# Kernel tuning notes

Hardware: AMD Instinct MI355X
Metric: run time of the kernel (lower is better)

Reference implementation:

```python
import math
import jax
import jax.numpy as jnp
from jax import lax
import numpy as np

D_MODEL = 1024
BATCH = 4
SEQ = 4096
DEPTH = 2

GRID_W = 64

NA_HEADS = 8
NA_HEAD_DIM = 64
NA_WIN_ROWS = 8
NA_WIN_COLS = 16
NA_QBLOCK = 16
NA_KBLOCK = NA_QBLOCK + NA_WIN_COLS
WIDTH_A = NA_HEADS * NA_HEAD_DIM

GLA_HEADS = 4
GLA_DK = 64
GLA_DV = 128
GLA_RANK = 16
GLA_GATE_NORM = 16.0
WIDTH_B = GLA_HEADS * GLA_DV

HGRN_HEADS = 4
HGRN_DIM = 128
WIDTH_C = HGRN_HEADS * HGRN_DIM

SSD_HEADS = 8
SSD_HEAD_DIM = 64
SSD_GROUPS = 2
SSD_STATE = 128
SSD_CONV = 4
SSD_CHUNK = 64
WIDTH_D = SSD_HEADS * SSD_HEAD_DIM
SSD_CONV_CH = WIDTH_D + 2 * SSD_GROUPS * SSD_STATE
CONV_PAD = (SSD_CONV // 2, (SSD_CONV - 1) // 2)

REC_CHUNK = 16

N_EVEN = (DEPTH + 1) // 2
N_ODD = DEPTH // 2
EVEN_SPLITS = (WIDTH_A, WIDTH_A, WIDTH_A, WIDTH_A, GLA_HEADS * GLA_DK, GLA_HEADS * GLA_DK, WIDTH_B, WIDTH_B, GLA_RANK, GLA_RANK)
ODD_SPLITS = (WIDTH_C, WIDTH_C, WIDTH_C, WIDTH_C, WIDTH_C, WIDTH_D, SSD_CONV_CH, SSD_HEADS, SSD_HEADS)
EVEN_IN = 4 * WIDTH_A + 2 * GLA_HEADS * GLA_DK + 2 * WIDTH_B + 2 * GLA_RANK
ODD_IN = 5 * WIDTH_C + WIDTH_D + SSD_CONV_CH + 2 * SSD_HEADS

DEEPNORM_ALPHA = (2 * DEPTH) ** 0.25
DEEPNORM_BETA = (8 * DEPTH) ** -0.25
LN_EPS = 1e-5
RMS_EPS = 1e-6


def split_cols(t, sizes):
    idx = np.cumsum(np.array(sizes))[:-1].tolist()
    return jnp.split(t, idx, axis=-1)


def layer_norm(x, g, b):
    xf = x.astype(jnp.float32)
    mu = jnp.mean(xf, -1, keepdims=True)
    var = jnp.mean(jnp.square(xf - mu), -1, keepdims=True)
    return ((xf - mu) * lax.rsqrt(var + LN_EPS) * g + b).astype(x.dtype)


def rms_norm(x, g):
    xf = x.astype(jnp.float32)
    return xf * lax.rsqrt(jnp.mean(jnp.square(xf), -1, keepdims=True) + RMS_EPS) * g.astype(jnp.float32)


def neighbourhood_attention(q, k, v, rpb):
    bsz, seq, heads, dh = q.shape
    rows = seq // GRID_W
    kr = min(NA_WIN_ROWS, rows)
    ncb = GRID_W // NA_QBLOCK
    r = jnp.arange(rows)
    row_start = jnp.clip(r - kr // 2, 0, rows - kr)
    key_rows = row_start[:, None] + jnp.arange(kr)[None, :]
    blk_start = jnp.clip(jnp.arange(ncb) * NA_QBLOCK - NA_WIN_COLS // 2, 0, GRID_W - NA_KBLOCK)
    key_cols = blk_start[:, None] + jnp.arange(NA_KBLOCK)[None, :]
    q_cols = (jnp.arange(ncb) * NA_QBLOCK)[:, None] + jnp.arange(NA_QBLOCK)[None, :]
    col_start = jnp.clip(q_cols - NA_WIN_COLS // 2, 0, GRID_W - NA_WIN_COLS)
    kc = key_cols[:, None, :]
    cs = col_start[:, :, None]
    col_ok = (kc >= cs) & (kc < cs + NA_WIN_COLS)
    nk = kr * NA_KBLOCK
    valid = jnp.broadcast_to(col_ok[:, :, None, :], (ncb, NA_QBLOCK, kr, NA_KBLOCK)).reshape(ncb, NA_QBLOCK, nk)
    dr_idx = key_rows - r[:, None] + NA_WIN_ROWS - 1
    dc_idx = jnp.clip(kc - q_cols[:, :, None], 1 - NA_WIN_COLS, NA_WIN_COLS - 1) + NA_WIN_COLS - 1
    bias = rpb[:, dr_idx[:, None, None, :, None], dc_idx[None, :, :, None, :]]
    bias = bias.reshape(heads, rows, ncb, NA_QBLOCK, nk).transpose(1, 2, 0, 3, 4).astype(jnp.float32)
    k_grid = k.reshape(bsz, rows, GRID_W, heads, dh)
    v_grid = v.reshape(bsz, rows, GRID_W, heads, dh)
    g_r = key_rows[:, None, :, None]
    g_c = key_cols[None, :, None, :]
    kg = k_grid[:, g_r, g_c].reshape(bsz, rows, ncb, nk, heads, dh)
    vg = v_grid[:, g_r, g_c].reshape(bsz, rows, ncb, nk, heads, dh)
    qb = q.reshape(bsz, rows, ncb, NA_QBLOCK, heads, dh)
    s = jnp.einsum('brnqhd,brnkhd->brnhqk', qb, kg).astype(jnp.float32) * (dh ** -0.5) + bias[None]
    s = jnp.where(valid[None, None, :, None], s, -jnp.inf)
    p = jax.nn.softmax(s, axis=-1).astype(v.dtype)
    o = jnp.einsum('brnhqk,brnkhd->brnqhd', p, vg)
    return o.reshape(bsz, seq, heads, dh)


def chunked_gated_recurrence(q, k, v, log_f):
    bsz, heads, seq, kd = q.shape
    vd = v.shape[-1]
    n = seq // REC_CHUNK
    q, k, log_f = [t.astype(jnp.float32).reshape(bsz, heads, n, REC_CHUNK, kd) for t in (q, k, log_f)]
    v = v.astype(jnp.float32).reshape(bsz, heads, n, REC_CHUNK, vd)
    b = jnp.cumsum(log_f, axis=3)
    mask = jnp.tril(jnp.ones((REC_CHUNK, REC_CHUNK), dtype=bool))
    diff = b[:, :, :, :, None, :] - b[:, :, :, None, :, :]
    decay_ij = jnp.exp(jnp.where(mask[:, :, None], diff, -jnp.inf))
    attn = jnp.einsum('bhnik,bhnjk,bhnijk->bhnij', q, k, decay_ij)
    o = jnp.einsum('bhnij,bhnjv->bhniv', attn, v)
    b_last = b[:, :, :, -1:, :]
    u = jnp.einsum('bhnjk,bhnjv->bhnkv', k * jnp.exp(b_last - b), v)
    chunk_decay = jnp.exp(b_last[:, :, :, 0, :])

    def step(s, inp):
        d, u_n = inp
        return d[..., None] * s + u_n, s

    s0 = jnp.zeros((bsz, heads, kd, vd), jnp.float32)
    _, s_prev = lax.scan(step, s0, (jnp.moveaxis(chunk_decay, 2, 0), jnp.moveaxis(u, 2, 0)))
    s_prev = jnp.moveaxis(s_prev, 0, 2)
    o = o + jnp.einsum('bhnik,bhnkv->bhniv', q * jnp.exp(b), s_prev)
    return o.reshape(bsz, heads, seq, vd)


def bidir_gated_recurrence(q, v, k_fwd, lf_fwd, k_bwd, lf_bwd):
    rev = lambda t: jnp.flip(t, axis=2)
    fwd = chunked_gated_recurrence(q, k_fwd, v, lf_fwd)
    bwd = rev(chunked_gated_recurrence(rev(q), rev(k_bwd), rev(v), rev(lf_bwd)))
    return fwd + bwd


def ssd_chunked(x, a, bm, cm):
    bsz, seq, heads, hp = x.shape
    groups, ns = bm.shape[2], bm.shape[3]
    rep = heads // groups
    n = seq // SSD_CHUNK
    x = x.astype(jnp.float32).reshape(bsz, n, SSD_CHUNK, groups, rep, hp)
    a = a.astype(jnp.float32).reshape(bsz, n, SSD_CHUNK, groups, rep).transpose(0, 3, 4, 1, 2)
    bm = bm.astype(jnp.float32).reshape(bsz, n, SSD_CHUNK, groups, ns)
    cm = cm.astype(jnp.float32).reshape(bsz, n, SSD_CHUNK, groups, ns)
    a_cum = jnp.cumsum(a, axis=-1)
    mask = jnp.tril(jnp.ones((SSD_CHUNK, SSD_CHUNK), dtype=bool))
    seg = jnp.exp(jnp.where(mask, a_cum[..., :, None] - a_cum[..., None, :], -jnp.inf))
    cb = jnp.einsum('bnigs,bnjgs->bgnij', cm, bm)
    y = jnp.einsum('bgnij,bgrnij,bnjgrp->bnigrp', cb, seg, x)
    decay_states = jnp.exp(a_cum[..., -1:] - a_cum)
    states = jnp.einsum('bnjgs,bgrnj,bnjgrp->bngrps', bm, decay_states, x)
    chunk_decay = jnp.exp(a_cum[..., -1])

    def step(s, inp):
        d, st = inp
        return d[..., None, None] * s + st, s

    s0 = jnp.zeros((bsz, groups, rep, hp, ns), jnp.float32)
    _, s_prev = lax.scan(step, s0, (jnp.moveaxis(chunk_decay, 3, 0), jnp.moveaxis(states, 1, 0)))
    s_prev = jnp.moveaxis(s_prev, 0, 1)
    y = y + jnp.einsum('bnigs,bgrni,bngrps->bnigrp', cm, jnp.exp(a_cum), s_prev)
    return y.reshape(bsz, seq, heads, hp)


def even_mixer(h, w_in, rpb, gla_w_up, gla_b, gla_norm_g, w_out):
    bsz, seq, _ = h.shape
    aq, ak, av, ag, bq, bk, bv, bg, lr_f, lr_b = split_cols(h @ w_in, EVEN_SPLITS)

    def heads(t, nh):
        return t.reshape(bsz, seq, nh, -1)

    def bhld(t, nh):
        return heads(t, nh).transpose(0, 2, 1, 3)

    ya = neighbourhood_attention(heads(aq, NA_HEADS), heads(ak, NA_HEADS), heads(av, NA_HEADS), rpb)
    ya = ya.reshape(bsz, seq, WIDTH_A) * jax.nn.silu(ag)

    def log_gate(lr, d):
        z = (lr @ gla_w_up[d] + gla_b[d]).astype(jnp.float32)
        return bhld(jax.nn.log_sigmoid(z) / GLA_GATE_NORM, GLA_HEADS)

    qb = bhld(bq, GLA_HEADS) * (GLA_DK ** -0.5)
    kb = bhld(bk, GLA_HEADS)
    ob = bidir_gated_recurrence(qb, bhld(bv, GLA_HEADS), kb, log_gate(lr_f, 0), kb, log_gate(lr_b, 1))
    ob = rms_norm(ob, gla_norm_g).transpose(0, 2, 1, 3).reshape(bsz, seq, WIDTH_B)
    yb = ob.astype(h.dtype) * jax.nn.silu(bg)
    return jnp.concatenate([ya, yb], axis=-1) @ w_out


def odd_mixer(h, w_in, lb, hgrn_norm_g, conv_w, conv_b, dt_bias, a_log, d_skip, ssm_norm_g, w_out):
    bsz, seq, _ = h.shape
    cq, cf_f, cf_b, ci, cg, dz, dxbc, dt_f, dt_b = split_cols(h @ w_in, ODD_SPLITS)

    def bhld(t, nh):
        return t.reshape(bsz, seq, nh, -1).transpose(0, 2, 1, 3)

    log_lb = jnp.log(lb)
    log_ub = jnp.log1p(-lb)

    def forget(z):
        z = z.astype(jnp.float32)
        log_f = jnp.logaddexp(log_lb, log_ub + jax.nn.log_sigmoid(z))
        k = (1.0 - lb) * jax.nn.sigmoid(-z)
        return bhld(k, HGRN_HEADS), bhld(log_f, HGRN_HEADS)

    k_f, lf_f = forget(cf_f)
    k_b, lf_b = forget(cf_b)
    qc = bhld(cq, HGRN_HEADS) * (HGRN_DIM ** -0.5)
    oc = bidir_gated_recurrence(qc, bhld(ci, HGRN_HEADS), k_f, lf_f, k_b, lf_b)
    oc = rms_norm(oc, hgrn_norm_g).transpose(0, 2, 1, 3).reshape(bsz, seq, WIDTH_C)
    yc = oc.astype(h.dtype) * jax.nn.silu(cg)

    xbc = lax.conv_general_dilated(dxbc, conv_w[:, None, :], (1,), [CONV_PAD],
                                   dimension_numbers=('NWC', 'WIO', 'NWC'),
                                   feature_group_count=SSD_CONV_CH)
    xbc = jax.nn.silu(xbc + conv_b)
    xs, bm, cm = split_cols(xbc, (WIDTH_D, SSD_GROUPS * SSD_STATE, SSD_GROUPS * SSD_STATE))
    xs = xs.reshape(bsz, seq, SSD_HEADS, SSD_HEAD_DIM).astype(jnp.float32)
    bm = bm.reshape(bsz, seq, SSD_GROUPS, SSD_STATE)
    cm = cm.reshape(bsz, seq, SSD_GROUPS, SSD_STATE)

    def dir_inputs(dt_raw, d):
        dt = jax.nn.softplus(dt_raw.astype(jnp.float32) + dt_bias[d].astype(jnp.float32))
        return xs * dt[..., None], dt * (-jnp.exp(a_log[d].astype(jnp.float32)))

    x_fw, a_fw = dir_inputs(dt_f, 0)
    x_bw, a_bw = dir_inputs(dt_b, 1)
    rev = lambda t: jnp.flip(t, axis=1)
    y = (ssd_chunked(x_fw, a_fw, bm, cm)
         + rev(ssd_chunked(rev(x_bw), rev(a_bw), rev(bm), rev(cm)))
# ... rest of the reference not shown
```

## Files before the change

### kernel.hip

```cpp
#include <hip/hip_runtime.h>
#include <hip/hip_cooperative_groups.h>
#include <cstdio>
namespace cg = cooperative_groups;

typedef unsigned short bf16;
using bf16x8 = __attribute__((ext_vector_type(8))) short;
using f32x4 = __attribute__((ext_vector_type(4))) float;

#define M_TOK 16384
#define DM 1024
#define SEQ 4096
#define EVEN_N 3616
#define EVEN_NP 3712
#define ODD_N 4112
#define ODD_NP 4224
#define ALPHA 1.4142135623730951f

#define WS_MOD 0ull
#define WS_LB (WS_MOD + 98304ull)
#define WS_WEI (WS_LB + 2048ull)
#define WS_WEO (WS_WEI + 3712ull * 2048)
#define WS_WOI (WS_WEO + 1024ull * 2048)
#define WS_WOO (WS_WOI + 4224ull * 2048)
#define WS_H (WS_WOO + 1024ull * 2048)
#define WS_PROJ (WS_H + 16384ull * 2048)
#define WS_O (WS_PROJ + 16384ull * 4112 * 2)
#define WS_ST WS_O
#define WS_DEC (WS_O + 2ull * 16384 * 512 * 4)
#define WS_SSQ (WS_DEC + 2ull * 16 * 64 * 128 * 4)
#define WS_BAR (WS_SSQ + 2ull * 16384 * 4)
#define WS_END (WS_BAR + 16384ull)

struct P {
  const float *x, *c, *ada_w, *ada_b, *ln_g, *ln_b, *e_w_in, *e_rpb, *gla_w_up, *gla_b, *gla_g, *e_w_out;
  const float *o_w_in, *hgrn_lb, *hgrn_g, *conv_w, *conv_b, *dt_bias, *a_log, *d_skip, *ssm_g, *o_w_out;
  float* out;
  unsigned char* ws;
};

__device__ __forceinline__ bf16 f2bf(float f) {
  unsigned u = __float_as_uint(f);
  u += 0x7fffu + ((u >> 16) & 1u);
  return (bf16)(u >> 16);
}
__device__ __forceinline__ float bf2f(bf16 h) { return __uint_as_float(((unsigned)h) << 16); }
__device__ __forceinline__ float silu_f(float v) { return v / (1.f + __expf(-v)); }
__device__ __forceinline__ float sigmoid_f(float v) { return 1.f / (1.f + __expf(-v)); }
__device__ __forceinline__ float log_sigmoid_f(float z) { return fminf(z, 0.f) - log1pf(__expf(-fabsf(z))); }
__device__ __forceinline__ float softplus_f(float z) { return fmaxf(z, 0.f) + log1pf(__expf(-fabsf(z))); }
__device__ __forceinline__ float wave_sum(float v) {
#pragma unroll
  for (int o = 32; o > 0; o >>= 1) v += __shfl_xor(v, o, 64);
  return v;
}

__device__ __forceinline__ void transpose_item(const float* __restrict__ src, int N, bf16* __restrict__ dst, int li, unsigned char* smem) {
  float* tile = (float*)smem;
  const int tid = threadIdx.x;
  const int kt = li & 15, ntile = li >> 4;
#pragma unroll
  for (int i = 0; i < 16; ++i) {
    int row = i * 4 + (tid >> 6), col = tid & 63;
    int n = ntile * 64 + col;
    float v = (n < N) ? src[(size_t)(kt * 64 + row) * N + n] : 0.f;
    tile[row * 65 + col] = v;
  }
  __syncthreads();
#pragma unroll
  for (int i = 0; i < 16; ++i) {
    int r = i * 4 + (tid >> 6), cc = tid & 63;
    dst[(size_t)(ntile * 64 + r) * 1024 + kt * 64 + cc] = f2bf(tile[cc * 65 + r]);
  }
}

__device__ __forceinline__ void mod_item(const P& p, int idx, unsigned char* smem) {
  float* cond = (float*)smem;
  float* red = cond + 4096;
  const int tid = threadIdx.x;
  const int l = idx / 192, nc = idx % 192;
  for (int e = tid; e < 4096; e += 256) cond[e] = silu_f(p.c[e]);
  __syncthreads();
// ... 26 lines not shown
    else if (it < T1) transpose_item(p.e_w_out, 1024, (bf16*)(p.ws + WS_WEO), it - T0, smem);
    else if (it < T2) transpose_item(p.o_w_in, ODD_N, (bf16*)(p.ws + WS_WOI), it - T1, smem);
    else if (it < T3) transpose_item(p.o_w_out, 1024, (bf16*)(p.ws + WS_WOO), it - T2, smem);
    else {
      float* lbv = (float*)(p.ws + WS_LB);
      for (int j = threadIdx.x; j < 512; j += 256) {
        float a = p.hgrn_lb[j], bb = p.hgrn_lb[512 + j];
        lbv[j] = 1.f / (1.f + __expf(a - bb));
      }
    }
    __syncthreads();
  }
}

__device__ __forceinline__ void phase_h0(const P& p) {
  const float* mod = (const float*)(p.ws + WS_MOD);
  bf16* hb = (bf16*)(p.ws + WS_H);
  const size_t total = (size_t)M_TOK * 128;
  for (size_t i = (size_t)blockIdx.x * 256 + threadIdx.x; i < total; i += (size_t)gridDim.x * 256) {
    int m = (int)(i >> 7), n = (int)(i & 127) * 8, b = m >> 12;
    const float4* xp = (const float4*)(p.x + (size_t)m * 1024 + n);
    const float4* sh = (const float4*)(mod + (size_t)b * 3072 + n);
    const float4* sc = (const float4*)(mod + (size_t)b * 3072 + 1024 + n);
    float4 x0 = xp[0], x1 = xp[1], s0 = sh[0], s1 = sh[1], c0 = sc[0], c1 = sc[1];
    uint4 o;
    o.x = (unsigned)f2bf(x0.x * (1.f + c0.x) + s0.x) | ((unsigned)f2bf(x0.y * (1.f + c0.y) + s0.y) << 16);
    o.y = (unsigned)f2bf(x0.z * (1.f + c0.z) + s0.z) | ((unsigned)f2bf(x0.w * (1.f + c0.w) + s0.w) << 16);
    o.z = (unsigned)f2bf(x1.x * (1.f + c1.x) + s1.x) | ((unsigned)f2bf(x1.y * (1.f + c1.y) + s1.y) << 16);
    o.w = (unsigned)f2bf(x1.z * (1.f + c1.z) + s1.z) | ((unsigned)f2bf(x1.w * (1.f + c1.w) + s1.w) << 16);
    *(uint4*)(hb + (size_t)m * 1024 + n) = o;
  }
}

#define LSTR 72
using u32x4 = __attribute__((ext_vector_type(4))) unsigned;
__device__ __forceinline__ u32x4 gload16_asm(const void* ptr) {
  u32x4 r;
  asm volatile("global_load_dwordx4 %0, %1, off" : "=v"(r) : "v"(ptr));
  return r;
}
template <int EPI>
__device__ __forceinline__ void gemm_tile(const bf16* __restrict__ A, const bf16* __restrict__ Bt, int m0, int n0,
                                          unsigned char* smem, bf16* __restrict__ C, int ldc, int nreal,
                                          const float* __restrict__ X, float* __restrict__ R, const float* __restrict__ gate) {
  bf16* As = (bf16*)smem;
  bf16* Bs = As + 2 * 128 * LSTR;
  const int tid = threadIdx.x, lane = tid & 63, wave = tid >> 6;
  const int wm = wave >> 1, wn = wave & 1;
  f32x4 acc[4][4];
#pragma unroll
  for (int i = 0; i < 4; ++i)
#pragma unroll
    for (int j = 0; j < 4; ++j) acc[i][j] = (f32x4){0.f, 0.f, 0.f, 0.f};
  u32x4 ra[4], rb[4];
  const int lrow = tid >> 3, lkc = tid & 7;
  const bf16* Ag = A + (size_t)(m0 + lrow) * 1024 + lkc * 8;
  const bf16* Bg = Bt + (size_t)(n0 + lrow) * 1024 + lkc * 8;
#pragma unroll
  for (int i = 0; i < 4; ++i) {
    ra[i] = *(const u32x4*)(Ag + (size_t)i * 32 * 1024);
    rb[i] = *(const u32x4*)(Bg + (size_t)i * 32 * 1024);
  }
#pragma unroll
  for (int i = 0; i < 4; ++i) {
    *(u32x4*)(As + (lrow + i * 32) * LSTR + lkc * 8) = ra[i];
    *(u32x4*)(Bs + (lrow + i * 32) * LSTR + lkc * 8) = rb[i];
  }
  __syncthreads();
  for (int kt = 0; kt < 16; ++kt) {
    const int buf = kt & 1;
    {
      const int kn = (kt + 1 < 16) ? kt + 1 : kt;
#pragma unroll
      for (int i = 0; i < 4; ++i) {
        ra[i] = gload16_asm(Ag + (size_t)i * 32 * 1024 + kn * 64);
        rb[i] = gload16_asm(Bg + (size_t)i * 32 * 1024 + kn * 64);
      }
    }
    const bf16* Ab = As + buf * 128 * LSTR;
    const bf16* Bb = Bs + buf * 128 * LSTR;
#pragma unroll
    for (int s = 0; s < 2; ++s) {
      bf16x8 wf[4], xf[4];
#pragma unroll
      for (int i = 0; i < 4; ++i) {
        wf[i] = *(const bf16x8*)(Bb + (wn * 64 + i * 16 + (lane & 15)) * LSTR + s * 32 + (lane >> 4) * 8);
        xf[i] = *(const bf16x8*)(Ab + (wm * 64 + i * 16 + (lane & 15)) * LSTR + s * 32 + (lane >> 4) * 8);
      }
#pragma unroll
      for (int i = 0; i < 4; ++i)
#pragma unroll
        for (int j = 0; j < 4; ++j) acc[i][j] = __builtin_amdgcn_mfma_f32_16x16x32_bf16(wf[i], xf[j], acc[i][j], 0, 0, 0);
    }
    asm volatile("s_waitcnt vmcnt(0)"
                 : "+v"(ra[0]), "+v"(ra[1]), "+v"(ra[2]), "+v"(ra[3]), "+v"(rb[0]), "+v"(rb[1]), "+v"(rb[2]), "+v"(rb[3])
                 :
                 : "memory");
    {
      bf16* Aw = As + (buf ^ 1) * 128 * LSTR;
      bf16* Bw = Bs + (buf ^ 1) * 128 * LSTR;
#pragma unroll
      for (int i = 0; i < 4; ++i) {
        *(u32x4*)(Aw + (lrow + i * 32) * LSTR + lkc * 8) = ra[i];
        *(u32x4*)(Bw + (lrow + i * 32) * LSTR + lkc * 8) = rb[i];
      }
    }
    __syncthreads();
  }
#pragma unroll
  for (int i = 0; i < 4; ++i) {
    const int n = n0 + wn * 64 + i * 16 + (lane >> 4) * 4;
#pragma unroll
    for (int j = 0; j < 4; ++j) {
      const int m = m0 + wm * 64 + j * 16 + (lane & 15);
      f32x4 a = acc[i][j];
      if (EPI == 0) {
        if (n < nreal) {
          uint2 o;
          o.x = (unsigned)f2bf(a[0]) | ((unsigned)f2bf(a[1]) << 16);
          o.y = (unsigned)f2bf(a[2]) | ((unsigned)f2bf(a[3]) << 16);
          *(uint2*)(C + (size_t)m * ldc + n) = o;
        }
      } else {
        const int b = m >> 12;
        float4 xv = *(const float4*)(X + (size_t)m * 1024 + n);
        float4 g = *(const float4*)(gate + (size_t)b * 3072 + n);
        float4 o;
        o.x = ALPHA * xv.x + g.x * a[0];
        o.y = ALPHA * xv.y + g.y * a[1];
        o.z = ALPHA * xv.z + g.z * a[2];
        o.w = ALPHA * xv.w + g.w * a[3];
        *(float4*)(R + (size_t)m * 1024 + n) = o;
      }
    }
  }
}

template <int EPI>
// ... 161 lines not shown
  __device__ __forceinline__ void init(const P& p, int d_, int h, int k) {
    d = d_; ch = h * K + k;
    if (MODE == 0) {
#pragma unroll
      for (int r = 0; r < 16; ++r) w[r] = p.gla_w_up[(d * 16 + r) * 256 + ch];
      bias = p.gla_b[d * 256 + ch];
      lb = 0.f;
    } else {
      lb = ((const float*)(p.ws + WS_LB))[ch];
      bias = 0.f;
    }
  }
  __device__ __forceinline__ void eval_vals(bf16 a, bf16 bz, const bf16* lr, float& g, float& kval, float& qval) const {
    if (MODE == 0) {
      uint4 u0 = *(const uint4*)(lr);
      uint4 u1 = *(const uint4*)(lr + 8);
      float z = bias;
      z += w[0] * __uint_as_float(u0.x << 16) + w[1] * __uint_as_float(u0.x & 0xffff0000u);
      z += w[2] * __uint_as_float(u0.y << 16) + w[3] * __uint_as_float(u0.y & 0xffff0000u);
      z += w[4] * __uint_as_float(u0.z << 16) + w[5] * __uint_as_float(u0.z & 0xffff0000u);
      z += w[6] * __uint_as_float(u0.w << 16) + w[7] * __uint_as_float(u0.w & 0xffff0000u);
      z += w[8] * __uint_as_float(u1.x << 16) + w[9] * __uint_as_float(u1.x & 0xffff0000u);
      z += w[10] * __uint_as_float(u1.y << 16) + w[11] * __uint_as_float(u1.y & 0xffff0000u);
      z += w[12] * __uint_as_float(u1.z << 16) + w[13] * __uint_as_float(u1.z & 0xffff0000u);
      z += w[14] * __uint_as_float(u1.w << 16) + w[15] * __uint_as_float(u1.w & 0xffff0000u);
      g = log_sigmoid_f(z) * (1.f / 16.f);
      kval = bf2f(bz);
      qval = bf2f(a) * 0.125f;
    } else {
      const float z = bf2f(bz);
      const float e = __expf(-z);
      const float sg = 1.f / (1.f + e);
      kval = (1.f - lb) * e * sg;
      g = log1pf(-kval);
      qval = bf2f(a) * 0.08838834764831845f;
    }
  }
  __device__ __forceinline__ void eval(const bf16* row, float& g, float& kval, float& qval) const {
    if (MODE == 0) {
      uint4 u0 = *(const uint4*)(row + 3584 + d * 16);
      uint4 u1 = *(const uint4*)(row + 3584 + d * 16 + 8);
      float z = bias;
      z += w[0] * __uint_as_float(u0.x << 16) + w[1] * __uint_as_float(u0.x & 0xffff0000u);
      z += w[2] * __uint_as_float(u0.y << 16) + w[3] * __uint_as_float(u0.y & 0xffff0000u);
      z += w[4] * __uint_as_float(u0.z << 16) + w[5] * __uint_as_float(u0.z & 0xffff0000u);
      z += w[6] * __uint_as_float(u0.w << 16) + w[7] * __uint_as_float(u0.w & 0xffff0000u);
      z += w[8] * __uint_as_float(u1.x << 16) + w[9] * __uint_as_float(u1.x & 0xffff0000u);
      z += w[10] * __uint_as_float(u1.y << 16) + w[11] * __uint_as_float(u1.y & 0xffff0000u);
      z += w[12] * __uint_as_float(u1.z << 16) + w[13] * __uint_as_float(u1.z & 0xffff0000u);
      z += w[14] * __uint_as_float(u1.w << 16) + w[15] * __uint_as_float(u1.w & 0xffff0000u);
      g = log_sigmoid_f(z) * (1.f / 16.f);
      kval = bf2f(row[2304 + ch]);
      qval = bf2f(row[2048 + ch]) * 0.125f;
    } else {
      const float z = bf2f(row[512 + d * 512 + ch]);
      const float e = __expf(-z);
      const float sg = 1.f / (1.f + e);
      kval = (1.f - lb) * e * sg;
      g = log1pf(-kval);
      qval = bf2f(row[ch]) * 0.08838834764831845f;
    }
  }
};

template <int MODE>
__device__ __forceinline__ void stage_vt(const bf16* proj, int h, bf16* VT) {
  constexpr int LDP = MODE == 0 ? EVEN_N : ODD_N;
  constexpr int VOFF = MODE == 0 ? 2560 : 1536;
  const int j = threadIdx.x & 63, cgp = threadIdx.x >> 6;
#pragma unroll
  for (int cc = 0; cc < 4; ++cc) {
    const int c = cgp * 4 + cc;
    uint4 u = *(const uint4*)(proj + (size_t)j * LDP + VOFF + h * 128 + c * 8);
    bf16* dst = VT + (c * 8) * 72 + j;
    dst[0 * 72] = (bf16)(u.x & 0xffffu); dst[1 * 72] = (bf16)(u.x >> 16);
    dst[2 * 72] = (bf16)(u.y & 0xffffu); dst[3 * 72] = (bf16)(u.y >> 16);
    dst[4 * 72] = (bf16)(u.z & 0xffffu); dst[5 * 72] = (bf16)(u.z >> 16);
    dst[6 * 72] = (bf16)(u.w & 0xffffu); dst[7 * 72] = (bf16)(u.w >> 16);
  }
}

__device__ __forceinline__ uint2 pack4(f32x4 a) {
  uint2 o;
  o.x = (unsigned)f2bf(a[0]) | ((unsigned)f2bf(a[1]) << 16);
  o.y = (unsigned)f2bf(a[2]) | ((unsigned)f2bf(a[3]) << 16);
  return o;
}

template <int K, int MODE>
__device__ __forceinline__ void rec_pass1_item(const P& p, int item, unsigned char* smem) {
  constexpr int LDP = MODE == 0 ? EVEN_N : ODD_N;
  const int h = item & 3, blk = (item >> 2) & 63, b = item >> 8;
// ... 105 lines not shown
        st3 = dc[q].w * st3 + __uint_as_float(u[q].y & 0xffff0000u);
      }
    }
  }
}

template <int K, int MODE>
__device__ __forceinline__ void rec_pass3_item(const P& p, int item, unsigned char* smem) {
  constexpr int LDP = MODE == 0 ? EVEN_N : ODD_N;
  constexpr int KS = K + 8;
  constexpr int GOFF = MODE == 0 ? 3072 : 2048;
  constexpr int YOFF = MODE == 0 ? 512 : 0;
  const int h = item & 3, blk = (item >> 2) & 63, b = item >> 8;
  bf16* QI = (bf16*)smem;
  bf16* KI = QI + 64 * KS;
  bf16* VT = KI + 64 * KS;
  bf16* AI = VT + 128 * 72;
  float* CV = (float*)(AI + 64 * 72);
  float* SSQ = CV + K;
  bf16* LRB = (bf16*)(SSQ + 256);
  const bf16* proj = (const bf16*)(p.ws + WS_PROJ) + (size_t)(b * 4096 + blk * 64) * LDP;
  const bf16* ST = (const bf16*)(p.ws + WS_ST);
  bf16* yb = (bf16*)(p.ws + WS_H);
  const int tid = threadIdx.x, lane = tid & 63, wave = tid >> 6;
  stage_vt<MODE>(proj, h, VT);
  f32x4 o[2][4];
#pragma unroll
  for (int vv = 0; vv < 2; ++vv)
#pragma unroll
    for (int it = 0; it < 4; ++it) o[vv][it] = (f32x4){0.f, 0.f, 0.f, 0.f};
#pragma unroll 1
  for (int d = 0; d < 2; ++d) {
    if (d) __syncthreads();
    {
      constexpr int QOFF = MODE == 0 ? 2048 : 0;
      const int zoff = MODE == 0 ? 2304 : 512 + d * 512;
#pragma unroll
      for (int i = 0; i < K / 32; ++i) {
        const int c = i * 256 + tid;
        const int ch = c % (K / 8), j = c / (K / 8);
        *(uint4*)(QI + j * KS + ch * 8) = *(const uint4*)(proj + (size_t)j * LDP + QOFF + h * K + ch * 8);
        *(uint4*)(KI + j * KS + ch * 8) = *(const uint4*)(proj + (size_t)j * LDP + zoff + h * K + ch * 8);
      }
      if (MODE == 0 && tid < 128) {
        const int ch = tid & 1, j = tid >> 1;
        *(uint4*)(LRB + j * 16 + ch * 8) = *(const uint4*)(proj + (size_t)j * LDP + 3584 + d * 16 + ch * 8);
      }
    }
    __syncthreads();
    if (tid < 2 * K) {
      const int k = tid % K, half = tid / K;
      GateC<K, MODE> gc;
      gc.init(p, d, h, k);
      float run = 0.f;
      if (half) {
#pragma unroll 4
        for (int i = 32; i < 64; ++i) {
          const int j = d ? 63 - i : i;
          float g, kv, qv;
          gc.eval_vals(QI[j * KS + k], KI[j * KS + k], LRB + j * 16, g, kv, qv);
          run += g;
          QI[j * KS + k] = f2bf(qv * __expf(run));
          KI[j * KS + k] = f2bf(kv * __expf(-run));
        }
      } else {
#pragma unroll 4
// ... 18 lines not shown
        bf16x8 qf = *(const bf16x8*)(QI + (wave * 16 + (lane & 15)) * KS + ks * 32 + (lane >> 4) * 8);
#pragma unroll
        for (int jt = 0; jt < 4; ++jt) {
          bf16x8 kf = *(const bf16x8*)(KI + (jt * 16 + (lane & 15)) * KS + ks * 32 + (lane >> 4) * 8);
          a[jt] = __builtin_amdgcn_mfma_f32_16x16x32_bf16(kf, qf, a[jt], 0, 0, 0);
        }
      }
      const int i = wave * 16 + (lane & 15);
#pragma unroll
      for (int jt = 0; jt < 4; ++jt) {
        const int j0 = jt * 16 + (lane >> 4) * 4;
        f32x4 m;
#pragma unroll
        for (int r = 0; r < 4; ++r) {
          const int j = j0 + r;
          const bool valid = d ? (j >= i) : (j <= i);
          m[r] = valid ? a[jt][r] : 0.f;
        }
        *(uint2*)(AI + i * 72 + j0) = pack4(m);
      }
    }
    __syncthreads();
#pragma unroll
    for (int ks = 0; ks < 2; ++ks) {
      bf16x8 vf0 = *(const bf16x8*)(VT + ((wave * 2 + 0) * 16 + (lane & 15)) * 72 + ks * 32 + (lane >> 4) * 8);
      bf16x8 vf1 = *(const bf16x8*)(VT + ((wave * 2 + 1) * 16 + (lane & 15)) * 72 + ks * 32 + (lane >> 4) * 8);
#pragma unroll
      for (int it = 0; it < 4; ++it) {
        bf16x8 af = *(const bf16x8*)(AI + (it * 16 + (lane & 15)) * 72 + ks * 32 + (lane >> 4) * 8);
        o[0][it] = __builtin_amdgcn_mfma_f32_16x16x32_bf16(vf0, af, o[0][it], 0, 0, 0);
        o[1][it] = __builtin_amdgcn_mfma_f32_16x16x32_bf16(vf1, af, o[1][it], 0, 0, 0);
      }
    }
    const bf16* stb = ST + (size_t)((((d * 4 + b) * 4 + h) * 64 + blk)) * 128 * K;
#pragma unroll
    for (int ks = 0; ks < K / 32; ++ks) {
      const int kk = ks * 32 + (lane >> 4) * 8;
      float4 c0 = *(const float4*)(CV + kk), c1 = *(const float4*)(CV + kk + 4);
      bf16x8 sf[2];
#pragma unroll
      for (int vv = 0; vv < 2; ++vv) {
        uint4 u = *(const uint4*)(stb + (size_t)((wave * 2 + vv) * 16 + (lane & 15)) * K + kk);
        uint4 w;
        w.x = (unsigned)f2bf(__uint_as_float(u.x << 16) * c0.x) | ((unsigned)f2bf(__uint_as_float(u.x & 0xffff0000u) * c0.y) << 16);
        w.y = (unsigned)f2bf(__uint_as_float(u.y << 16) * c0.z) | ((unsigned)f2bf(__uint_as_float(u.y & 0xffff0000u) * c0.w) << 16);
        w.z = (unsigned)f2bf(__uint_as_float(u.z << 16) * c1.x) | ((unsigned)f2bf(__uint_as_float(u.z & 0xffff0000u) * c1.y) << 16);
        w.w = (unsigned)f2bf(__uint_as_float(u.w << 16) * c1.z) | ((unsigned)f2bf(__uint_as_float(u.w & 0xffff0000u) * c1.w) << 16);
        sf[vv] = *(bf16x8*)&w;
      }
#pragma unroll
      for (int it = 0; it < 4; ++it) {
        bf16x8 qf = *(const bf16x8*)(QI + (it * 16 + (lane & 15)) * KS + kk);
        o[0][it] = __builtin_amdgcn_mfma_f32_16x16x32_bf16(sf[0], qf, o[0][it], 0, 0, 0);
        o[1][it] = __builtin_amdgcn_mfma_f32_16x16x32_bf16(sf[1], qf, o[1][it], 0, 0, 0);
      }
    }
  }
  {
    float ss[4];
#pragma unroll
    for (int it = 0; it < 4; ++it) {
      float s = 0.f;
#pragma unroll
      for (int vv = 0; vv < 2; ++vv)
#pragma unroll
        for (int r = 0; r < 4; ++r) s += o[vv][it][r] * o[vv][it][r];
      s += __shfl_xor(s, 16, 64);
      s += __shfl_xor(s, 32, 64);
      ss[it] = s;
    }
    if (lane < 16) {
#pragma unroll
      for (int it = 0; it < 4; ++it) SSQ[wave * 64 + it * 16 + lane] = ss[it];
    }
    __syncthreads();
// ... 194 lines not shown
  }
  __syncthreads();
  f32x4 gt[4];
#pragma unroll
  for (int jt = 0; jt < 4; ++jt) gt[jt] = (f32x4){0.f, 0.f, 0.f, 0.f};
#pragma unroll
  for (int ks = 0; ks < 4; ++ks) {
    bf16x8 cf = *(const bf16x8*)(CI + (wave * 16 + (lane & 15)) * 136 + ks * 32 + (lane >> 4) * 8);
#pragma unroll
    for (int jt = 0; jt < 4; ++jt) {
      bf16x8 bfv = *(const bf16x8*)(BI + (jt * 16 + (lane & 15)) * 136 + ks * 32 + (lane >> 4) * 8);
      gt[jt] = __builtin_amdgcn_mfma_f32_16x16x32_bf16(bfv, cf, gt[jt], 0, 0, 0);
    }
  }
  __syncthreads();
  float ssq_acc[4] = {0.f, 0.f, 0.f, 0.f};
#pragma unroll 1
  for (int rp = 0; rp < 4; ++rp) {
    const int head = g * 4 + rp;
#pragma unroll 1
    for (int q = 0; q < 2; ++q) {
      const int cc = wave * 2 + q;
      float v8[8];
      conv8(p, projb, t, head * 64 + cc * 8, v8);
#pragma unroll
      for (int e = 0; e < 8; ++e) XT[(cc * 8 + e) * 72 + lane] = f2bf(v8[e]);
    }
    f32x4 o[4];
#pragma unroll
    for (int it = 0; it < 4; ++it) o[it] = (f32x4){0.f, 0.f, 0.f, 0.f};
#pragma unroll 1
    for (int dir = 0; dir < 2; ++dir) {
      const int c = dir * 4 + rp;
      {
        const int i = wave * 16 + (lane & 15);
        const float aci = ACUM[c * 64 + i];
#pragma unroll
        for (int jt = 0; jt < 4; ++jt) {
          const int j0 = jt * 16 + (lane >> 4) * 4;
          f32x4 m;
#pragma unroll
          for (int r = 0; r < 4; ++r) {
            const int j = j0 + r;
            const bool valid = dir ? (j >= i) : (j <= i);
            const float arg = fminf(aci - ACUM[c * 64 + j], 0.f);
            m[r] = valid ? gt[jt][r] * __expf(arg) * DTV[c * 64 + j] : 0.f;
          }
          *(uint2*)(AI + i * 72 + j0) = pack4(m);
        }
      }
      __syncthreads();
#pragma unroll
      for (int ks = 0; ks < 2; ++ks) {
        bf16x8 xf = *(const bf16x8*)(XT + (wave * 16 + (lane & 15)) * 72 + ks * 32 + (lane >> 4) * 8);
#pragma unroll
        for (int it = 0; it < 4; ++it) {
          bf16x8 af = *(const bf16x8*)(AI + (it * 16 + (lane & 15)) * 72 + ks * 32 + (lane >> 4) * 8);
          o[it] = __builtin_amdgcn_mfma_f32_16x16x32_bf16(xf, af, o[it], 0, 0, 0);
        }
      }
      f32x4 tI[4];
#pragma unroll
      for (int it = 0; it < 4; ++it) tI[it] = (f32x4){0.f, 0.f, 0.f, 0.f};
      const bf16* stb = ST + (size_t)(((dir * 4 + b) * 8 + head) * 64 + blk) * 8192;
#pragma unroll
      for (int ks = 0; ks < 4; ++ks) {
        bf16x8 sf = *(const bf16x8*)(stb + (size_t)(wave * 16 + (lane & 15)) * 128 + ks * 32 + (lane >> 4) * 8);
#pragma unroll
        for (int it = 0; it < 4; ++it) {
          bf16x8 cf = *(const bf16x8*)(CI + (it * 16 + (lane & 15)) * 136 + ks * 32 + (lane >> 4) * 8);
          tI[it] = __builtin_amdgcn_mfma_f32_16x16x32_bf16(sf, cf, tI[it], 0, 0, 0);
        }
      }
#pragma unroll
      for (int it = 0; it < 4; ++it) {
        const float ea = __expf(ACUM[c * 64 + it * 16 + (lane & 15)]);
#pragma unroll
        for (int r = 0; r < 4; ++r) o[it][r] += ea * tI[it][r];
      }
      __syncthreads();
    }
    {
      const float dsk = p.d_skip[head];
      const int p0 = wave * 16 + (lane >> 4) * 4;
      float4 gg = *(const float4*)(p.ssm_g + head * 64 + p0);
#pragma unroll
      for (int it = 0; it < 4; ++it) {
        const int i = it * 16 + (lane & 15);
        const size_t tok = (size_t)b * 4096 + blk * 64 + i;
        uint2 zu = *(const uint2*)(projb + (size_t)(blk * 64 + i) * ODD_N + 2560 + head * 64 + p0);
        f32x4 y;
        y[0] = (o[it][0] + dsk * bf2f(XT[(p0 + 0) * 72 + i])) * silu_f(__uint_as_float(zu.x << 16));
        y[1] = (o[it][1] + dsk * bf2f(XT[(p0 + 1) * 72 + i])) * silu_f(__uint_as_float(zu.x & 0xffff0000u));
        y[2] = (o[it][2] + dsk * bf2f(XT[(p0 + 2) * 72 + i])) * silu_f(__uint_as_float(zu.y << 16));
        y[3] = (o[it][3] + dsk * bf2f(XT[(p0 + 3) * 72 + i])) * silu_f(__uint_as_float(zu.y & 0xffff0000u));
        ssq_acc[it] += y[0] * y[0] + y[1] * y[1] + y[2] * y[2] + y[3] * y[3];
        y[0] *= gg.x; y[1] *= gg.y; y[2] *= gg.z; y[3] *= gg.w;
        *(uint2*)(yb + tok * 1024 + 512 + head * 64 + p0) = pack4(y);
      }
    }
// ... 73 lines not shown
    unsigned nloc = b.st[0], nx = b.st[1];
    if (nloc == 0u) { xcd_barrier_complete(bar, b.x, nloc, nx); b.st[0] = nloc; b.st[1] = nx; }
    const unsigned old = xb_add(&bar[XB_XSUB(b.x)], 1u);
    const unsigned gen = old / nloc;
    if (old + 1u == (gen + 1u) * nloc) {
      __builtin_amdgcn_fence(__ATOMIC_RELEASE, "agent");
      asm volatile("s_waitcnt vmcnt(0)" ::: "memory");
      const unsigned og = xb_add(&bar[XB_TOP], 1u);
      const unsigned tg = og / nx;
      if (og + 1u == (tg + 1u) * nx) xb_add(&bar[XB_TOPGEN], 1u);
      else XB_SPIN(xb_ld(&bar[XB_TOPGEN]) == tg, bar);
      __builtin_amdgcn_fence(__ATOMIC_ACQUIRE, "agent");
      xb_add(&bar[XB_XGEN(b.x)], 1u);
      asm volatile("s_waitcnt vmcnt(0)" ::: "memory");
    } else {
      XB_SPIN(xb_ld(&bar[XB_XGEN(b.x)]) == gen, bar);
      __builtin_amdgcn_fence(__ATOMIC_ACQUIRE, "agent");
      asm volatile("s_waitcnt vmcnt(0)" ::: "memory");
    }
  }
  __syncthreads();
}

#define NPHASE 18
#ifndef REPG
#define REPG 1
#endif
#ifndef REPN
#define REPN 1
#endif
#ifndef REP3
#define REP3 1
#endif
__global__ void __launch_bounds__(256, 2) mega(P p, int ph_lo, int ph_hi) {
  __shared__ __align__(16) unsigned char smem[73728 + 16];
  cg::grid_group grid = cg::this_grid();
  if (ph_lo < 0) grid.sync();
  if (threadIdx.x == 0) *(uint4*)(smem + 73728) = make_uint4(0u, 0u, 0u, 0u);
  __syncthreads();
  XcdBarrier xb = xcd_barrier_post((unsigned*)(p.ws + WS_BAR), (volatile LAS unsigned*)(smem + 73728));
  const float* mod = (const float*)(p.ws + WS_MOD);
#define IN(k) (ph_lo <= (k) && (k) < ph_hi)
#define SYNC(k) if (IN(k) && (k) + 1 < ph_hi) xcd_barrier(xb);
  if (IN(0)) phase_setup(p, smem);
  SYNC(0)
  if (IN(1)) phase_h0(p);
  SYNC(1)
  if (IN(2)) for (int rep = 0; rep < REPG; ++rep)
    phase_gemm<0>((const bf16*)(p.ws + WS_H), (const bf16*)(p.ws + WS_WEI), EVEN_NP / 128, smem,
                  (bf16*)(p.ws + WS_PROJ), EVEN_N, EVEN_N, nullptr, nullptr, nullptr);
  SYNC(2)
  if (IN(3)) {
    for (int it = blockIdx.x; it < 1024 + 2048 * REPN; it += gridDim.x) {
      if (it < 1024) rec_pass1_item<64, 0>(p, it, smem); else na_item(p, (it - 1024) & 2047, smem);
      __syncthreads();
    }
  }
  SYNC(3)
  if (IN(4)) phase_rec_scan<64>(p);
  SYNC(4)
  if (IN(5)) {
    for (int it = blockIdx.x; it < 1024; it += gridDim.x) { rec_pass3_item<64, 0>(p, it, smem); __syncthreads(); }
  }
  SYNC(5)
  if (IN(6))
    phase_gemm<1>((const bf16*)(p.ws + WS_H), (const bf16*)(p.ws + WS_WEO), 8, smem, nullptr, 0, 0, p.x, p.out,
                  mod + 2048);
  SYNC(6)
  if (IN(7)) phase_ln(p, 0, true);
  SYNC(7)
  if (IN(8)) for (int rep = 0; rep < REPG; ++rep)
    phase_gemm<0>((const bf16*)(p.ws + WS_H), (const bf16*)(p.ws + WS_WOI), ODD_NP / 128, smem,
                  (bf16*)(p.ws + WS_PROJ), ODD_N, ODD_N, nullptr, nullptr, nullptr);
  SYNC(8)
  if (IN(9)) {
    for (int it = blockIdx.x; it < 1024; it += gridDim.x) { rec_pass1_item<128, 1>(p, it, smem); __syncthreads(); }
  }
  SYNC(9)
  if (IN(10)) phase_rec_scan<128>(p);
  SYNC(10)
  if (IN(11)) {
    for (int it = blockIdx.x; it < 1024 * REP3; it += gridDim.x) { rec_pass3_item<128, 1>(p, it & 1023, smem); __syncthreads(); }
  }
  SYNC(11)
  if (IN(12)) {
    for (int it = blockIdx.x; it < 512; it += gridDim.x) { ssd_pass1_item(p, it, smem); __syncthreads(); }
  }
  SYNC(12)
  if (IN(13)) phase_ssd_scan(p);
  SYNC(13)
  if (IN(14)) {
    for (int it = blockIdx.x; it < 512; it += gridDim.x) { ssd_pass3_item(p, it, smem); __syncthreads(); }
  }
  SYNC(14)
  if (IN(15)) phase_ssd_norm(p);
  SYNC(15)
  if (IN(16))
    phase_gemm<1>((const bf16*)(p.ws + WS_H), (const bf16*)(p.ws + WS_WOO), 8, smem, nullptr, 0, 0, p.out, p.out,
                  mod + 4 * 3072 + 2048);
  SYNC(16)
  if (IN(17)) phase_ln(p, 1, false);
}

extern "C" void kernel_launch(void* const* d_in, const int* in_sizes, int n_in, void* d_out, int out_size, void* d_ws,
                              size_t ws_size, hipStream_t stream) {
  static int grid_blocks = 0;
  if (!grid_blocks) {
    int dev = 0, cus = 0, per_cu = 0;
    hipGetDevice(&dev);
    hipDeviceGetAttribute(&cus, hipDeviceAttributeMultiprocessorCount, dev);
    hipOccupancyMaxActiveBlocksPerMultiprocessor(&per_cu, mega, 256, 0);
    if (per_cu < 1) per_cu = 1;
    if (per_cu > 2) per_cu = 2;
    grid_blocks = cus * per_cu;
    if (n_in != 22 || ws_size < WS_END) {
      fprintf(stderr, "kernel_launch: unexpected n_in %d / ws_size %zu (need %llu)\n", n_in, ws_size, (unsigned long long)WS_END);
      grid_blocks = -1;
    }
  }
  if (grid_blocks < 0) return;
  P p{};
  const float** f = (const float**)&p;
  for (int i = 0; i < 22; ++i) f[i] = (const float*)d_in[i];
  p.out = (float*)d_out;
  p.ws = (unsigned char*)d_ws;
// ... 11 lines not shown
```

Measured before the change: 1.527 ms.

## Deepen GEMM prefetch with swizzled LDS, prefetch state loads, use fast intrinsics

The GEMM tile gets a three-stage register prefetch with partial vmcnt waits and an XOR-swizzled LDS layout with no padding (stride 64), replacing the padded stride-72 layout. In the recurrence and SSD pass-3 items, the state tiles are loaded from global memory early so those loads overlap the preceding intra-chunk compute. f2bf now uses the native bf16 conversion, and log1pf is replaced by __logf in the gate computations, which trades accuracy for speed when the kval values are small. REPS and REPR repetition macros are added for profiling and default to 1.

```diff
diff --git a/kernel.hip b/kernel.hip
--- a/kernel.hip
+++ b/kernel.hip
@@ -39,14 +39,19 @@
 };
 
 __device__ __forceinline__ bf16 f2bf(float f) {
-  unsigned u = __float_as_uint(f);
-  u += 0x7fffu + ((u >> 16) & 1u);
-  return (bf16)(u >> 16);
+  __bf16 h = (__bf16)f;
+  return *(bf16*)&h;
+}
+using u32x4 = __attribute__((ext_vector_type(4))) unsigned;
+__device__ __forceinline__ u32x4 gload16_asm(const void* ptr) {
+  u32x4 r;
+  asm volatile("global_load_dwordx4 %0, %1, off" : "=v"(r) : "v"(ptr));
+  return r;
 }
 __device__ __forceinline__ float bf2f(bf16 h) { return __uint_as_float(((unsigned)h) << 16); }
 __device__ __forceinline__ float silu_f(float v) { return v / (1.f + __expf(-v)); }
 __device__ __forceinline__ float sigmoid_f(float v) { return 1.f / (1.f + __expf(-v)); }
-__device__ __forceinline__ float log_sigmoid_f(float z) { return fminf(z, 0.f) - log1pf(__expf(-fabsf(z))); }
+__device__ __forceinline__ float log_sigmoid_f(float z) { return fminf(z, 0.f) - __logf(1.f + __expf(-fabsf(z))); }
 __device__ __forceinline__ float softplus_f(float z) { return fmaxf(z, 0.f) + log1pf(__expf(-fabsf(z))); }
 __device__ __forceinline__ float wave_sum(float v) {
 #pragma unroll
@@ -139,13 +144,7 @@
   }
 }
 
-#define LSTR 72
-using u32x4 = __attribute__((ext_vector_type(4))) unsigned;
-__device__ __forceinline__ u32x4 gload16_asm(const void* ptr) {
-  u32x4 r;
-  asm volatile("global_load_dwordx4 %0, %1, off" : "=v"(r) : "v"(ptr));
-  return r;
-}
+#define LSTR 64
 template <int EPI>
 __device__ __forceinline__ void gemm_tile(const bf16* __restrict__ A, const bf16* __restrict__ Bt, int m0, int n0,
                                           unsigned char* smem, bf16* __restrict__ C, int ldc, int nreal,
@@ -159,29 +158,54 @@
   for (int i = 0; i < 4; ++i)
 #pragma unroll
     for (int j = 0; j < 4; ++j) acc[i][j] = (f32x4){0.f, 0.f, 0.f, 0.f};
-  u32x4 ra[4], rb[4];
+  u32x4 ra[3][4], rb[3][4];
   const int lrow = tid >> 3, lkc = tid & 7;
+  const int lsw = (lkc ^ (lrow & 7)) * 8;
   const bf16* Ag = A + (size_t)(m0 + lrow) * 1024 + lkc * 8;
   const bf16* Bg = Bt + (size_t)(n0 + lrow) * 1024 + lkc * 8;
 #pragma unroll
+  for (int t = 0; t < 3; ++t)
+#pragma unroll
+    for (int i = 0; i < 4; ++i) {
+      ra[t][i] = gload16_asm(Ag + (size_t)i * 32 * 1024 + t * 64);
+      rb[t][i] = gload16_asm(Bg + (size_t)i * 32 * 1024 + t * 64);
+    }
+  asm volatile("s_waitcnt vmcnt(16)"
+               : "+v"(ra[0][0]), "+v"(ra[0][1]), "+v"(ra[0][2]), "+v"(ra[0][3]), "+v"(rb[0][0]), "+v"(rb[0][1]), "+v"(rb[0][2]), "+v"(rb[0][3])
+               :: "memory");
+#pragma unroll
   for (int i = 0; i < 4; ++i) {
-    ra[i] = *(const u32x4*)(Ag + (size_t)i * 32 * 1024);
-    rb[i] = *(const u32x4*)(Bg + (size_t)i * 32 * 1024);
-  }
-#pragma unroll
-  for (int i = 0; i < 4; ++i) {
-    *(u32x4*)(As + (lrow + i * 32) * LSTR + lkc * 8) = ra[i];
-    *(u32x4*)(Bs + (lrow + i * 32) * LSTR + lkc * 8) = rb[i];
-  }
-  __syncthreads();
+    *(u32x4*)(As + (lrow + i * 32) * LSTR + lsw) = ra[0][i];
+    *(u32x4*)(Bs + (lrow + i * 32) * LSTR + lsw) = rb[0][i];
+  }
+  __syncthreads();
+#pragma unroll
   for (int kt = 0; kt < 16; ++kt) {
     const int buf = kt & 1;
-    {
-      const int kn = (kt + 1 < 16) ? kt + 1 : kt;
+    if (kt + 1 < 16) {
+      const int sn = (kt + 1) % 3;
+      if (kt + 2 < 16) {
+        asm volatile("s_waitcnt vmcnt(8)"
+                     : "+v"(ra[sn][0]), "+v"(ra[sn][1]), "+v"(ra[sn][2]), "+v"(ra[sn][3]), "+v"(rb[sn][0]), "+v"(rb[sn][1]), "+v"(rb[sn][2]), "+v"(rb[sn][3])
+                     :: "memory");
+      } else {
+        asm volatile("s_waitcnt vmcnt(0)"
+                     : "+v"(ra[sn][0]), "+v"(ra[sn][1]), "+v"(ra[sn][2]), "+v"(ra[sn][3]), "+v"(rb[sn][0]), "+v"(rb[sn][1]), "+v"(rb[sn][2]), "+v"(rb[sn][3])
+                     :: "memory");
+      }
+      bf16* Aw = As + (buf ^ 1) * 128 * LSTR;
+      bf16* Bw = Bs + (buf ^ 1) * 128 * LSTR;
 #pragma unroll
       for (int i = 0; i < 4; ++i) {
-        ra[i] = gload16_asm(Ag + (size_t)i * 32 * 1024 + kn * 64);
-        rb[i] = gload16_asm(Bg + (size_t)i * 32 * 1024 + kn * 64);
+        *(u32x4*)(Aw + (lrow + i * 32) * LSTR + lsw) = ra[sn][i];
+        *(u32x4*)(Bw + (lrow + i * 32) * LSTR + lsw) = rb[sn][i];
+      }
+    }
+    if (kt + 3 < 16) {
+#pragma unroll
+      for (int i = 0; i < 4; ++i) {
+        ra[kt % 3][i] = gload16_asm(Ag + (size_t)i * 32 * 1024 + (kt + 3) * 64);
+        rb[kt % 3][i] = gload16_asm(Bg + (size_t)i * 32 * 1024 + (kt + 3) * 64);
       }
     }
     const bf16* Ab = As + buf * 128 * LSTR;
@@ -191,26 +215,13 @@
       bf16x8 wf[4], xf[4];
 #pragma unroll
       for (int i = 0; i < 4; ++i) {
-        wf[i] = *(const bf16x8*)(Bb + (wn * 64 + i * 16 + (lane & 15)) * LSTR + s * 32 + (lane >> 4) * 8);
-        xf[i] = *(const bf16x8*)(Ab + (wm * 64 + i * 16 + (lane & 15)) * LSTR + s * 32 + (lane >> 4) * 8);
+        wf[i] = *(const bf16x8*)(Bb + (wn * 64 + i * 16 + (lane & 15)) * LSTR + (((s * 4 + (lane >> 4)) ^ (lane & 7)) * 8));
+        xf[i] = *(const bf16x8*)(Ab + (wm * 64 + i * 16 + (lane & 15)) * LSTR + (((s * 4 + (lane >> 4)) ^ (lane & 7)) * 8));
       }
 #pragma unroll
       for (int i = 0; i < 4; ++i)
 #pragma unroll
         for (int j = 0; j < 4; ++j) acc[i][j] = __builtin_amdgcn_mfma_f32_16x16x32_bf16(wf[i], xf[j], acc[i][j], 0, 0, 0);
-    }
-    asm volatile("s_waitcnt vmcnt(0)"
-                 : "+v"(ra[0]), "+v"(ra[1]), "+v"(ra[2]), "+v"(ra[3]), "+v"(rb[0]), "+v"(rb[1]), "+v"(rb[2]), "+v"(rb[3])
-                 :
-                 : "memory");
-    {
-      bf16* Aw = As + (buf ^ 1) * 128 * LSTR;
-      bf16* Bw = Bs + (buf ^ 1) * 128 * LSTR;
-#pragma unroll
-      for (int i = 0; i < 4; ++i) {
-        *(u32x4*)(Aw + (lrow + i * 32) * LSTR + lkc * 8) = ra[i];
-        *(u32x4*)(Bw + (lrow + i * 32) * LSTR + lkc * 8) = rb[i];
-      }
     }
     __syncthreads();
   }
@@ -438,7 +449,7 @@
       const float e = __expf(-z);
       const float sg = 1.f / (1.f + e);
       kval = (1.f - lb) * e * sg;
-      g = log1pf(-kval);
+      g = __logf(1.f - kval);
       qval = bf2f(a) * 0.08838834764831845f;
     }
   }
@@ -463,7 +474,7 @@
       const float e = __expf(-z);
       const float sg = 1.f / (1.f + e);
       kval = (1.f - lb) * e * sg;
-      g = log1pf(-kval);
+      g = __logf(1.f - kval);
       qval = bf2f(row[ch]) * 0.08838834764831845f;
     }
   }
@@ -635,6 +646,13 @@
 #pragma unroll 1
   for (int d = 0; d < 2; ++d) {
     if (d) __syncthreads();
+    const bf16* stb = ST + (size_t)((((d * 4 + b) * 4 + h) * 64 + blk)) * 128 * K;
+    u32x4 stf[K / 32][2];
+#pragma unroll
+    for (int ks = 0; ks < K / 32; ++ks)
+#pragma unroll
+      for (int vv = 0; vv < 2; ++vv)
+        stf[ks][vv] = gload16_asm(stb + (size_t)((wave * 2 + vv) * 16 + (lane & 15)) * K + ks * 32 + (lane >> 4) * 8);
     {
       constexpr int QOFF = MODE == 0 ? 2048 : 0;
       const int zoff = MODE == 0 ? 2304 : 512 + d * 512;
@@ -719,7 +737,13 @@
         o[1][it] = __builtin_amdgcn_mfma_f32_16x16x32_bf16(vf1, af, o[1][it], 0, 0, 0);
       }
     }
-    const bf16* stb = ST + (size_t)((((d * 4 + b) * 4 + h) * 64 + blk)) * 128 * K;
+    if (K == 128) {
+      asm volatile("s_waitcnt vmcnt(0)"
+                   : "+v"(stf[0][0]), "+v"(stf[0][1]), "+v"(stf[1][0]), "+v"(stf[1][1]), "+v"(stf[K / 32 - 2][0]), "+v"(stf[K / 32 - 2][1]), "+v"(stf[K / 32 - 1][0]), "+v"(stf[K / 32 - 1][1])
+                   :: "memory");
+    } else {
+      asm volatile("s_waitcnt vmcnt(0)" : "+v"(stf[0][0]), "+v"(stf[0][1]), "+v"(stf[1][0]), "+v"(stf[1][1]) :: "memory");
+    }
 #pragma unroll
     for (int ks = 0; ks < K / 32; ++ks) {
       const int kk = ks * 32 + (lane >> 4) * 8;
@@ -727,7 +751,7 @@
       bf16x8 sf[2];
 #pragma unroll
       for (int vv = 0; vv < 2; ++vv) {
-        uint4 u = *(const uint4*)(stb + (size_t)((wave * 2 + vv) * 16 + (lane & 15)) * K + kk);
+        uint4 u; u.x = stf[ks][vv][0]; u.y = stf[ks][vv][1]; u.z = stf[ks][vv][2]; u.w = stf[ks][vv][3];
         uint4 w;
         w.x = (unsigned)f2bf(__uint_as_float(u.x << 16) * c0.x) | ((unsigned)f2bf(__uint_as_float(u.x & 0xffff0000u) * c0.y) << 16);
         w.y = (unsigned)f2bf(__uint_as_float(u.y << 16) * c0.z) | ((unsigned)f2bf(__uint_as_float(u.y & 0xffff0000u) * c0.w) << 16);
@@ -988,6 +1012,10 @@
 #pragma unroll 1
     for (int dir = 0; dir < 2; ++dir) {
       const int c = dir * 4 + rp;
+      const bf16* stb = ST + (size_t)(((dir * 4 + b) * 8 + head) * 64 + blk) * 8192;
+      u32x4 stf[4];
+#pragma unroll
+      for (int ks = 0; ks < 4; ++ks) stf[ks] = gload16_asm(stb + (size_t)(wave * 16 + (lane & 15)) * 128 + ks * 32 + (lane >> 4) * 8);
       {
         const int i = wave * 16 + (lane & 15);
         const float aci = ACUM[c * 64 + i];
@@ -1018,10 +1046,10 @@
       f32x4 tI[4];
 #pragma unroll
       for (int it = 0; it < 4; ++it) tI[it] = (f32x4){0.f, 0.f, 0.f, 0.f};
-      const bf16* stb = ST + (size_t)(((dir * 4 + b) * 8 + head) * 64 + blk) * 8192;
+      asm volatile("s_waitcnt vmcnt(0)" : "+v"(stf[0]), "+v"(stf[1]), "+v"(stf[2]), "+v"(stf[3]) :: "memory");
 #pragma unroll
       for (int ks = 0; ks < 4; ++ks) {
-        bf16x8 sf = *(const bf16x8*)(stb + (size_t)(wave * 16 + (lane & 15)) * 128 + ks * 32 + (lane >> 4) * 8);
+        bf16x8 sf = *(bf16x8*)&stf[ks];
 #pragma unroll
         for (int it = 0; it < 4; ++it) {
           bf16x8 cf = *(const bf16x8*)(CI + (it * 16 + (lane & 15)) * 136 + ks * 32 + (lane >> 4) * 8);
@@ -1161,6 +1189,12 @@
 #ifndef REP3
 #define REP3 1
 #endif
+#ifndef REPS
+#define REPS 1
+#endif
+#ifndef REPR
+#define REPR 1
+#endif
 __global__ void __launch_bounds__(256, 2) mega(P p, int ph_lo, int ph_hi) {
   __shared__ __align__(16) unsigned char smem[73728 + 16];
   cg::grid_group grid = cg::this_grid();
@@ -1189,7 +1223,7 @@
   if (IN(4)) phase_rec_scan<64>(p);
   SYNC(4)
   if (IN(5)) {
-    for (int it = blockIdx.x; it < 1024; it += gridDim.x) { rec_pass3_item<64, 0>(p, it, smem); __syncthreads(); }
+    for (int it = blockIdx.x; it < 1024 * REPR; it += gridDim.x) { rec_pass3_item<64, 0>(p, it & 1023, smem); __syncthreads(); }
   }
   SYNC(5)
   if (IN(6))
@@ -1203,23 +1237,23 @@
                   (bf16*)(p.ws + WS_PROJ), ODD_N, ODD_N, nullptr, nullptr, nullptr);
   SYNC(8)
   if (IN(9)) {
-    for (int it = blockIdx.x; it < 1024; it += gridDim.x) { rec_pass1_item<128, 1>(p, it, smem); __syncthreads(); }
+    for (int it = blockIdx.x; it < 1024 * REPR; it += gridDim.x) { rec_pass1_item<128, 1>(p, it & 1023, smem); __syncthreads(); }
   }
   SYNC(9)
   if (IN(10)) phase_rec_scan<128>(p);
   SYNC(10)
   if (IN(11)) {
-    for (int it = blockIdx.x; it < 1024 * REP3; it += gridDim.x) { rec_pass3_item<128, 1>(p, it & 1023, smem); __syncthreads(); }
+    for (int it = blockIdx.x; it < 1024 * REP3 * REPR; it += gridDim.x) { rec_pass3_item<128, 1>(p, it & 1023, smem); __syncthreads(); }
   }
   SYNC(11)
   if (IN(12)) {
-    for (int it = blockIdx.x; it < 512; it += gridDim.x) { ssd_pass1_item(p, it, smem); __syncthreads(); }
+    for (int it = blockIdx.x; it < 512 * REPS; it += gridDim.x) { ssd_pass1_item(p, it & 511, smem); __syncthreads(); }
   }
   SYNC(12)
   if (IN(13)) phase_ssd_scan(p);
   SYNC(13)
   if (IN(14)) {
-    for (int it = blockIdx.x; it < 512; it += gridDim.x) { ssd_pass3_item(p, it, smem); __syncthreads(); }
+    for (int it = blockIdx.x; it < 512 * REPS; it += gridDim.x) { ssd_pass3_item(p, it & 511, smem); __syncthreads(); }
   }
   SYNC(14)
   if (IN(15)) phase_ssd_norm(p);
```

After: 1.327 ms. 1.15x faster.
